# Optimization experiments

Hardware: AMD Instinct MI355X
Metric: run time of the kernel (lower is better)

Reference implementation:

```python
import math
import jax, jax.numpy as jnp
from jax import lax


D_MODEL = 1024
BATCH = 16
SEQ = 2048
DEPTH = 2
DEC_BATCH = 8
DEC_SEQ = 8192

D_PLE = 256
RW_HEADS = 8
RW_HEAD_DIM = 64
RW_WIDTH = RW_HEADS * RW_HEAD_DIM
W_LORA = 64
A_LORA = 64
RW_CONV_COLS = 3 * RW_WIDTH + 2 * W_LORA + A_LORA
DA_HEADS = 4
DA_QK_DIM = 64
DA_V_DIM = 2 * DA_QK_DIM
DA_WIDTH = DA_HEADS * DA_V_DIM
MIX_WIDTH = RW_WIDTH + DA_WIDTH
IN_COLS = RW_CONV_COLS + RW_WIDTH + 4 * DA_WIDTH
CONV_WIDTH = 3
Q_BLOCK = 128
NORM_EPS = 1e-6
LN_X_EPS = 64e-5
KK_EPS = 1e-12
ALIBI_MAX_BIAS = 8.0


def rmsnorm(x, g, eps=NORM_EPS):
    xf = x.astype(jnp.float32)
    y = xf * lax.rsqrt(jnp.mean(xf * xf, axis=-1, keepdims=True) + eps)
    return (y * g.astype(jnp.float32)).astype(x.dtype)


def centred_conv(x, w, b):
    pad = CONV_WIDTH // 2
    S = x.shape[1]
    xp = jnp.pad(x, ((0, 0), (pad, pad), (0, 0)))
    out = b
    for i in range(CONV_WIDTH):
        out = out + xp[:, i:i + S] * w[i]
    return out


def both_dirs(t):
    tm = jnp.moveaxis(t, 1, 0)
    return jnp.stack([tm, tm[::-1]], axis=1)


def rwkv7_mixer(c, w0, w_up, a0, a_up, k_k, k_a, r_k, ln_g, ln_b):
    f32 = jnp.float32
    B, S, _ = c.shape
    H, N = RW_HEADS, RW_HEAD_DIM
    o = 3 * RW_WIDTH
    r = c[..., :RW_WIDTH].astype(f32).reshape(B, S, H, N)
    k = c[..., RW_WIDTH:2 * RW_WIDTH].astype(f32).reshape(B, S, H, N)
    v = c[..., 2 * RW_WIDTH:o].astype(f32).reshape(B, S, H, N)
    zw = c[..., o:o + 2 * W_LORA].astype(f32).reshape(B, S, 2, W_LORA)
    za = c[..., o + 2 * W_LORA:].astype(f32)
    w_logit = w0.astype(f32) + jnp.einsum('bsdr,drc->bsdc', jnp.tanh(zw), w_up.astype(f32))
    decay = jnp.exp(-jnp.exp(-jax.nn.softplus(-w_logit) - 0.5)).reshape(B, S, 2, H, N)
    a = jax.nn.sigmoid(a0.astype(f32) + za @ a_up.astype(f32)).reshape(B, S, H, N)
    kk = k * k_k.astype(f32).reshape(H, N)
    kk = kk * lax.rsqrt(jnp.sum(kk * kk, axis=-1, keepdims=True) + KK_EPS)
    k = k * (1.0 + (a - 1.0) * k_a.astype(f32).reshape(H, N))
    dtm = jnp.moveaxis(decay, 1, 0)
    w_s = jnp.stack([dtm[:, :, 0], dtm[::-1, :, 1]], axis=1)
    xs = (both_dirs(r), w_s, both_dirs(k), both_dirs(v), both_dirs(-kk), both_dirs(kk * a))

    def step(state, inp):
        r_t, w_t, k_t, v_t, a_t, b_t = inp
        sa = jnp.einsum('dbhij,dbhj->dbhi', state, a_t)
        state = (state * w_t[..., None, :] + sa[..., :, None] * b_t[..., None, :]
                 + v_t[..., :, None] * k_t[..., None, :])
        y_t = jnp.einsum('dbhij,dbhj->dbhi', state, r_t)
        return state, y_t

    state0 = jnp.zeros((2, B, H, N, N), f32)
    _, ys = lax.scan(step, state0, xs)
    y = jnp.moveaxis(ys[:, 0] + ys[::-1, 1], 0, 1)
    mu = jnp.mean(y, axis=-1, keepdims=True)
    var = jnp.mean(jnp.square(y - mu), axis=-1, keepdims=True)
    y = ((y - mu) * lax.rsqrt(var + LN_X_EPS) * ln_g.astype(f32).reshape(H, N)
         + ln_b.astype(f32).reshape(H, N))
    bonus = jnp.sum(r * k * r_k.astype(f32), axis=-1, keepdims=True) * v
    return (y + bonus).reshape(B, S, RW_WIDTH)


def diff_attention_mixer(q, k, v, q_norm, k_norm, lam_vec, subln, lam_init):
    f32 = jnp.float32
    B, S, _ = q.shape
    H, d, dv = DA_HEADS, DA_QK_DIM, DA_V_DIM
    q = rmsnorm(q.reshape(B, S, H, 2, d), q_norm) * (d ** -0.5)
    k = rmsnorm(k.reshape(B, S, H, 2, d), k_norm)
    v = v.reshape(B, S, H, dv)
    lv = lam_vec.astype(f32)
    lam = jnp.exp(jnp.sum(lv[0] * lv[1])) - jnp.exp(jnp.sum(lv[2] * lv[3])) + lam_init
    slopes = 2.0 ** (-ALIBI_MAX_BIAS * jnp.arange(1, H + 1, dtype=f32) / H)
    nb = S // Q_BLOCK
    q_blocks = jnp.moveaxis(q.reshape(B, nb, Q_BLOCK, H, 2, d), 1, 0)
    starts = jnp.arange(nb, dtype=jnp.int32) * Q_BLOCK
    kpos = jnp.arange(S, dtype=jnp.int32)

    def attend(args):
        qb, q0 = args
        s = jnp.einsum('bqhmd,bkhmd->bhmqk', qb, k, preferred_element_type=f32)
        qpos = q0 + jnp.arange(Q_BLOCK, dtype=jnp.int32)
        dist = jnp.abs(qpos[:, None] - kpos[None, :]).astype(f32)
        s = s - slopes[None, :, None, None, None] * dist
        pr = jax.nn.softmax(s, axis=-1)
        att = pr[:, :, 0] - lam * pr[:, :, 1]
        return jnp.einsum('bhqk,bkhe->bqhe', att.astype(v.dtype), v)

    o = lax.map(attend, (q_blocks, starts))
    o = jnp.moveaxis(o, 0, 1).reshape(B, S, H, dv)
    o = rmsnorm(o, subln) * (1.0 - lam_init)
    return o.reshape(B, S, DA_WIDTH)


def hybrid_layer(h, p_i, lam_init, prm):
    u = rmsnorm(h, prm['norm_pre'])
    proj = u @ prm['w_in']
    o0 = RW_CONV_COLS
    o1 = o0 + RW_WIDTH
    o2 = o1 + DA_WIDTH
    o3 = o2 + DA_WIDTH
    o4 = o3 + DA_WIDTH
    c = centred_conv(proj[..., :o0], prm['rw_conv_w'], prm['rw_conv_b'])
    y_rw = rwkv7_mixer(c, prm['rw_w0'], prm['rw_w_up'], prm['rw_a0'], prm['rw_a_up'],
                       prm['rw_k_k'], prm['rw_k_a'], prm['rw_r_k'], prm['rw_ln_g'], prm['rw_ln_b'])
    y_rw = y_rw.astype(h.dtype) * jax.nn.silu(proj[..., o0:o1])
    y_da = diff_attention_mixer(proj[..., o1:o2], proj[..., o2:o3], proj[..., o3:o4],
                                prm['da_q_norm'], prm['da_k_norm'], prm['da_lambda'],
                                prm['da_subln'], lam_init)
    y_da = y_da.astype(h.dtype) * jax.nn.silu(proj[..., o4:])
    h = h + jnp.concatenate([y_rw, y_da], axis=-1) @ prm['w_out']
    e = rmsnorm(p_i @ prm['ple_proj'], prm['ple_norm'])
    gate = jax.nn.sigmoid(h @ prm['ple_gate_w'] + prm['ple_gate_b'])
    return h + gate * e


def run_trunk(x, p, params):
    h = x
    for i in range(DEPTH):
        prm = {name: arr[i] for name, arr in params.items()}
        lam_init = 0.8 - 0.6 * math.exp(-0.3 * i)
        h = hybrid_layer(h, p[i], lam_init, prm)
    return h


def setup_inputs(seed: int = 0) -> dict:
    key = jax.random.key(seed)
    ks = jax.random.split(key, 32)
    f32 = jnp.float32

    def nrm(k, shape, s):
        return s * jax.random.normal(k, shape, f32)

    return {
        'x_prompt': nrm(ks[0], (BATCH, SEQ, D_MODEL), 1.0),
        'x_sample': nrm(ks[1], (DEC_BATCH, DEC_SEQ, D_MODEL), 1.0),
        'p_prompt': nrm(ks[2], (DEPTH, BATCH, SEQ, D_PLE), 1.0),
        'p_sample': nrm(ks[3], (DEPTH, DEC_BATCH, DEC_SEQ, D_PLE), 1.0),
        'norm_pre': 1.0 + nrm(ks[4], (DEPTH, D_MODEL), 0.05),
        'w_in': nrm(ks[5], (DEPTH, D_MODEL, IN_COLS), D_MODEL ** -0.5),
        'w_out': nrm(ks[6], (DEPTH, MIX_WIDTH, D_MODEL), MIX_WIDTH ** -0.5),
        'rw_conv_w': jnp.array([0.25, 1.0, 0.25], f32)[None, :, None]
                     + nrm(ks[7], (DEPTH, CONV_WIDTH, RW_CONV_COLS), 0.05),
        'rw_conv_b': nrm(ks[8], (DEPTH, RW_CONV_COLS), 0.01),
        'rw_w0': nrm(ks[9], (DEPTH, 2, RW_WIDTH), 1.0) - 0.5,
        'rw_w_up': nrm(ks[10], (DEPTH, 2, W_LORA, RW_WIDTH), 0.5 * W_LORA ** -0.5),
        'rw_a0': nrm(ks[11], (DEPTH, RW_WIDTH), 0.1),
        'rw_a_up': nrm(ks[12], (DEPTH, A_LORA, RW_WIDTH), 0.5 * A_LORA ** -0.5),
        'rw_k_k': 0.85 + nrm(ks[13], (DEPTH, RW_WIDTH), 0.05),
        'rw_k_a': 1.0 + nrm(ks[14], (DEPTH, RW_WIDTH), 0.05),
        'rw_r_k': nrm(ks[15], (DEPTH, RW_HEADS, RW_HEAD_DIM), 0.1),
        'rw_ln_g': 1.0 + nrm(ks[16], (DEPTH, RW_WIDTH), 0.05),
        'rw_ln_b': nrm(ks[17], (DEPTH, RW_WIDTH), 0.01),
        'da_q_norm': 1.0 + nrm(ks[18], (DEPTH, 2, DA_QK_DIM), 0.05),
        'da_k_norm': 1.0 + nrm(ks[19], (DEPTH, 2, DA_QK_DIM), 0.05),
        'da_lambda': nrm(ks[20], (DEPTH, 4, DA_QK_DIM), 0.1),
        'da_subln': 1.0 + nrm(ks[21], (DEPTH, DA_V_DIM), 0.05),
        'ple_proj': nrm(ks[22], (DEPTH, D_PLE, D_MODEL), D_PLE ** -0.5),
        'ple_norm': 1.0 + nrm(ks[23], (DEPTH, D_MODEL), 0.05),
        'ple_gate_w': nrm(ks[24], (DEPTH, D_MODEL, D_MODEL), D_MODEL ** -0.5),
        'ple_gate_b': nrm(ks[25], (DEPTH, D_MODEL), 0.01),
    }


def reference(x_prompt, x_sample, p_prompt, p_sample, norm_pre, w_in, w_out,
              rw_conv_w, rw_conv_b, rw_w0, rw_w_up, rw_a0, rw_a_up, rw_k_k, rw_k_a, rw_r_k,
              rw_ln_g, rw_ln_b, da_q_norm, da_k_norm, da_lambda, da_subln,
              ple_proj, ple_norm, ple_gate_w, ple_gate_b):
    params = dict(norm_pre=norm_pre, w_in=w_in, w_out=w_out,
                  rw_conv_w=rw_conv_w, rw_conv_b=rw_conv_b, rw_w0=rw_w0, rw_w_up=rw_w_up,
                  rw_a0=rw_a0, rw_a_up=rw_a_up, rw_k_k=rw_k_k, rw_k_a=rw_k_a, rw_r_k=rw_r_k,
                  rw_ln_g=rw_ln_g, rw_ln_b=rw_ln_b, da_q_norm=da_q_norm, da_k_norm=da_k_norm,
                  da_lambda=da_lambda, da_subln=da_subln, ple_proj=ple_proj, ple_norm=ple_norm,
                  ple_gate_w=ple_gate_w, ple_gate_b=ple_gate_b)
    y_prompt = run_trunk(x_prompt, p_prompt, params)
    y_sample = run_trunk(x_sample, p_sample, params)
    return (y_prompt, y_sample)
```

## Files before the change

kernel.hip:

```cpp
#include <hip/hip_runtime.h>
#include <hip/hip_cooperative_groups.h>
#include <cstdio>
namespace cg = cooperative_groups;

#define DI __device__ __forceinline__
typedef __attribute__((ext_vector_type(8))) short bf16x8;
typedef __attribute__((ext_vector_type(16))) float f32x16;
typedef __attribute__((ext_vector_type(4))) float f32x4;
typedef __attribute__((ext_vector_type(2))) float f32x2;
typedef __attribute__((ext_vector_type(4))) unsigned u32x4;
typedef __attribute__((ext_vector_type(2))) unsigned u32x2;
typedef unsigned short bf16_t;
#define MFMA(a, b, c) __builtin_amdgcn_mfma_f32_32x32x16_bf16((a), (b), (c), 0, 0, 0)

constexpr int DM = 1024;
constexpr int NP = 16 * 2048;
constexpr int NS = 8 * 8192;
constexpr int NTOK = NP + NS;
constexpr int DPLE = 256;
constexpr int IN_COLS = 4288;
constexpr int NIN = 4352;
constexpr int CRW = 1792;
constexpr int GS = NS;
constexpr float LOG2E = 1.4426950408889634f;
// ... 113 lines not shown
  for (int tok = gw; tok < NTOK; tok += nw) {
    const float* hr = tok < NP ? h0 + (size_t)tok * DM : h1 + (size_t)(tok - NP) * DM;
    float ss = 0.f;
#pragma unroll
    for (int i = 0; i < 4; ++i) {
      f32x4 v = *(const f32x4*)(hr + i * 256 + lane * 4);
      ss += v[0] * v[0] + v[1] * v[1] + v[2] * v[2] + v[3] * v[3];
      u32x2 o = {pack2(v[0], v[1]), pack2(v[2], v[3])};
      *(u32x2*)(P.X + (size_t)tok * DM + i * 256 + lane * 4) = o;
    }
    for (int o = 32; o >= 1; o >>= 1) ss += __shfl_xor(ss, o);
    if (lane == 0) P.RS[tok] = rsqrtf(ss * (1.f / DM) + 1e-6f);
    const float* pr = tok < NP ? p0 + (size_t)tok * DPLE : p1 + (size_t)(tok - NP) * DPLE;
    f32x4 v = *(const f32x4*)(pr + lane * 4);
    u32x2 o = {pack2(v[0], v[1]), pack2(v[2], v[3])};
    *(u32x2*)(P.PB + (size_t)tok * DPLE + lane * 4) = o;
  }
}

constexpr int GSTR = 144;
constexpr int GA_BYTES = 256 * GSTR;
constexpr int GSTAGE = 2 * GA_BYTES;

DI void gemm_mainloop(const bf16_t* __restrict__ A, int lda, const bf16_t* __restrict__ Bw, int ldb, int K,
                      int m0, int n0, char* lds, f32x16 (&acc)[2][4]) {
  const int tid = opq(threadIdx.x), lane = tid & 63, w = tid >> 6, hh = lane >> 5, r = lane & 31;
  const int wm = w >> 1, wn = w & 1;
#pragma unroll
  for (int mi = 0; mi < 2; ++mi)
#pragma unroll
    for (int ni = 0; ni < 4; ++ni)
#pragma unroll
      for (int i = 0; i < 16; ++i) acc[mi][ni][i] = 0.f;
  const int lrow = tid >> 3, lkc = tid & 7;
  const bf16_t* ap = A + (size_t)(m0 + lrow) * lda + lkc * 8;
  const bf16_t* bp = Bw + (size_t)(n0 + lrow) * ldb + lkc * 8;
  const int nk = K >> 6;
  u32x4 ra[4], rb[4];
#pragma unroll
  for (int i = 0; i < 4; ++i) {
    ra[i] = *(const u32x4*)(ap + (size_t)(64 * i) * lda);
    rb[i] = *(const u32x4*)(bp + (size_t)(64 * i) * ldb);
  }
  __syncthreads();
#pragma unroll
  for (int i = 0; i < 4; ++i) {
    *(u32x4*)(lds + (lrow + 64 * i) * GSTR + lkc * 16) = ra[i];
    *(u32x4*)(lds + GA_BYTES + (lrow + 64 * i) * GSTR + lkc * 16) = rb[i];
  }
  __syncthreads();
  for (int kt = 0; kt < nk; ++kt) {
    const bool more = kt + 1 < nk;
    if (more) {
#pragma unroll
      for (int i = 0; i < 4; ++i) {
        ra[i] = *(const u32x4*)(ap + (size_t)(64 * i) * lda + (kt + 1) * 64);
        rb[i] = *(const u32x4*)(bp + (size_t)(64 * i) * ldb + (kt + 1) * 64);
      }
    }
    __builtin_amdgcn_sched_barrier(0);
    const char* sa = lds + (kt & 1) * GSTAGE + (wm * 64 + r) * GSTR + hh * 16;
    const char* sb = lds + (kt & 1) * GSTAGE + GA_BYTES + (wn * 128 + r) * GSTR + hh * 16;
    bf16x8 fa[2][2], fb[2][4];
#pragma unroll
    for (int mi = 0; mi < 2; ++mi) fa[0][mi] = *(const bf16x8*)(sa + mi * 32 * GSTR);
#pragma unroll
    for (int ni = 0; ni < 4; ++ni) fb[0][ni] = *(const bf16x8*)(sb + ni * 32 * GSTR);
#pragma unroll
    for (int ks = 0; ks < 4; ++ks) {
      if (ks < 3) {
#pragma unroll
        for (int mi = 0; mi < 2; ++mi) fa[(ks + 1) & 1][mi] = *(const bf16x8*)(sa + mi * 32 * GSTR + (ks + 1) * 32);
#pragma unroll
        for (int ni = 0; ni < 4; ++ni) fb[(ks + 1) & 1][ni] = *(const bf16x8*)(sb + ni * 32 * GSTR + (ks + 1) * 32);
      }
      __builtin_amdgcn_sched_barrier(0);
#pragma unroll
      for (int mi = 0; mi < 2; ++mi)
#pragma unroll
        for (int ni = 0; ni < 4; ++ni) acc[mi][ni] = MFMA(fb[ks & 1][ni], fa[ks & 1][mi], acc[mi][ni]);
      __builtin_amdgcn_sched_barrier(0);
    }
    if (more) {
      char* d = lds + ((kt + 1) & 1) * GSTAGE;
#pragma unroll
      for (int i = 0; i < 4; ++i) {
        *(u32x4*)(d + (lrow + 64 * i) * GSTR + lkc * 16) = ra[i];
        *(u32x4*)(d + GA_BYTES + (lrow + 64 * i) * GSTR + lkc * 16) = rb[i];
      }
    }
    __syncthreads();
  }
}

DI bool xcd_tile(int rd, int nM, int nN, int& mt, int& nt) {
  const int xcd = blockIdx.x & 7, j = blockIdx.x >> 3;
  const int u = (rd * 8 + xcd) * 32 + j;
  if (u >= nM * nN) return false;
  const int band = u / (8 * nN), rem = u % (8 * nN);
  nt = rem >> 3; mt = band * 8 + (rem & 7);
  return true;
}

DI void phase_inproj(const Params& P, int L, const Group& G, char* lds) {
  const int tid = opq(threadIdx.x), lane = tid & 63, w = tid >> 6, hh = lane >> 5, r = lane & 31;
  const int wm = w >> 1, wn = w & 1;
  const int nmt = G.ntok >> 8, ntile = nmt * 17;
  const bf16_t* A = P.X + (size_t)G.tok0 * DM;
  const bf16_t* Bw = P.WIN + (size_t)L * NIN * DM;
  for (int rd = 0; rd * 256 < ntile; ++rd) {
    int mt, nt;
    if (!xcd_tile(rd, nmt, 17, mt, nt)) continue;
    const int m0 = mt << 8, n0 = nt << 8;
    f32x16 acc[2][4];
    gemm_mainloop(A, DM, Bw, DM, DM, m0, n0, lds, acc);
    const int colw = n0 + wn * 128 + 4 * hh;
    if (nt < 7) {
#pragma unroll
      for (int mi = 0; mi < 2; ++mi) {
        const int row = m0 + wm * 64 + mi * 32 + r;
        const float rsv = P.RS[G.tok0 + row];
        bf16_t* dst = P.CR + (size_t)row * CRW + colw;
#pragma unroll
        for (int ni = 0; ni < 4; ++ni)
#pragma unroll
          for (int q4 = 0; q4 < 4; ++q4) {
            u32x2 o = {pack2(acc[mi][ni][4 * q4] * rsv, acc[mi][ni][4 * q4 + 1] * rsv),
                       pack2(acc[mi][ni][4 * q4 + 2] * rsv, acc[mi][ni][4 * q4 + 3] * rsv)};
            *(u32x2*)(dst + ni * 32 + q4 * 8) = o;
          }
      }
    } else if (nt < 9 || nt >= 15) {
      bf16_t* dbase = nt < 9 ? P.GRW : P.GDA;
      const int c0 = colw - (nt < 9 ? 1792 : 3840);
#pragma unroll
      for (int mi = 0; mi < 2; ++mi) {
        const int row = m0 + wm * 64 + mi * 32 + r;
        const float rsv = P.RS[G.tok0 + row];
        bf16_t* dst = dbase + (size_t)row * 512 + c0;
#pragma unroll
        for (int ni = 0; ni < 4; ++ni)
#pragma unroll
          for (int q4 = 0; q4 < 4; ++q4) {
            u32x2 o = {pack2(siluf_(acc[mi][ni][4 * q4] * rsv), siluf_(acc[mi][ni][4 * q4 + 1] * rsv)),
                       pack2(siluf_(acc[mi][ni][4 * q4 + 2] * rsv), siluf_(acc[mi][ni][4 * q4 + 3] * rsv))};
            *(u32x2*)(dst + ni * 32 + q4 * 8) = o;
          }
      }
    } else if (nt < 13) {
      const bool isq = nt < 11;
      bf16_t* dbase = isq ? P.Q : P.KB;
      const int c0 = colw - (isq ? 2304 : 2816);
      const float* g = (isq ? P.q_norm : P.k_norm) + L * 128 + 4 * hh;
      const float osc = isq ? 0.125f * LOG2E : 1.f;
#pragma unroll
      for (int mi = 0; mi < 2; ++mi) {
        const int row = m0 + wm * 64 + mi * 32 + r;
        const float rsv = P.RS[G.tok0 + row];
        bf16_t* dst = dbase + (size_t)row * 512 + c0;
#pragma unroll
        for (int gi = 0; gi < 2; ++gi) {
          float ss = 0.f;
#pragma unroll
          for (int t2 = 0; t2 < 2; ++t2)
#pragma unroll
            for (int i = 0; i < 16; ++i) { const float v = acc[mi][2 * gi + t2][i] * rsv; ss += v * v; }
          ss += __shfl_xor(ss, 32);
          const float sc = rsqrtf(ss * (1.f / 64.f) + 1e-6f) * rsv * osc;
#pragma unroll
          for (int t2 = 0; t2 < 2; ++t2)
#pragma unroll
            for (int q4 = 0; q4 < 4; ++q4) {
              const f32x4 gv = *(const f32x4*)(g + gi * 64 + t2 * 32 + q4 * 8);
              u32x2 o = {pack2(acc[mi][2 * gi + t2][4 * q4] * sc * gv[0], acc[mi][2 * gi + t2][4 * q4 + 1] * sc * gv[1]),
                         pack2(acc[mi][2 * gi + t2][4 * q4 + 2] * sc * gv[2], acc[mi][2 * gi + t2][4 * q4 + 3] * sc * gv[3])};
              *(u32x2*)(dst + (2 * gi + t2) * 32 + q4 * 8) = o;
            }
        }
      }
    } else {
      const int hd = (n0 + wn * 128 - 3328) >> 7;
      const int row0 = m0 + wm * 64;
      const int b = row0 / G.S, s0 = row0 % G.S;
#pragma unroll
      for (int mi = 0; mi < 2; ++mi) {
        const int s = s0 + mi * 32 + r;
        const float rsv = P.RS[G.tok0 + b * G.S + s];
        bf16_t* dst = P.VT + ((size_t)((b * 4 + hd) * 128 + 4 * hh)) * G.S + s;
        const size_t Sz = (size_t)G.S;
#pragma unroll
        for (int ni = 0; ni < 4; ++ni)
#pragma unroll
          for (int q4 = 0; q4 < 4; ++q4) {
            bf16_t* pq = dst + (size_t)(ni * 32 + 8 * q4) * Sz;
            pq[0] = f2bf(acc[mi][ni][4 * q4] * rsv);
            pq[Sz] = f2bf(acc[mi][ni][4 * q4 + 1] * rsv);
            pq[2 * Sz] = f2bf(acc[mi][ni][4 * q4 + 2] * rsv);
            pq[3 * Sz] = f2bf(acc[mi][ni][4 * q4 + 3] * rsv);
            __builtin_amdgcn_sched_barrier(0);
          }
      }
    }
  }
}

DI void phase_outproj(const Params& P, int L, char* lds) {
  const int tid = opq(threadIdx.x), lane = tid & 63, w = tid >> 6, hh = lane >> 5, r = lane & 31;
  const int wm = w >> 1, wn = w & 1;
  const float* h0 = L == 0 ? P.x_prompt : P.out;
  const float* h1 = L == 0 ? P.x_sample : P.out + (size_t)NP * DM;
  const int nmt = NTOK >> 8, ntile = nmt * 4;
  for (int rd2 = 0; rd2 * 256 < 2 * ntile; ++rd2) {
    const bool isE = rd2 * 256 >= ntile;
    int mt, nt;
    if (!xcd_tile(isE ? rd2 - ntile / 256 : rd2, nmt, 4, mt, nt)) continue;
    const int m0 = mt << 8, n0 = nt << 8;
    const int colw = n0 + wn * 128 + 4 * hh;
    f32x16 acc[2][4];
    if (!isE) {
      gemm_mainloop(P.X, DM, P.WOUT + (size_t)L * DM * DM, DM, DM, m0, n0, lds, acc);
#pragma unroll
      for (int mi = 0; mi < 2; ++mi) {
        const int row = m0 + wm * 64 + mi * 32 + r;
        const float* hr = (row < NP ? h0 + (size_t)row * DM : h1 + (size_t)(row - NP) * DM) + colw;
        float* op = P.out + (size_t)row * DM + colw;
        bf16_t* rp = P.R1 + (size_t)row * DM + colw;
#pragma unroll
        for (int ni = 0; ni < 4; ++ni)
#pragma unroll
          for (int q4 = 0; q4 < 4; ++q4) {
            f32x4 hv = *(const f32x4*)(hr + ni * 32 + q4 * 8);
            hv[0] += acc[mi][ni][4 * q4]; hv[1] += acc[mi][ni][4 * q4 + 1];
            hv[2] += acc[mi][ni][4 * q4 + 2]; hv[3] += acc[mi][ni][4 * q4 + 3];
            *(f32x4*)(op + ni * 32 + q4 * 8) = hv;
            u32x2 o = {pack2(hv[0], hv[1]), pack2(hv[2], hv[3])};
            *(u32x2*)(rp + ni * 32 + q4 * 8) = o;
          }
      }
    } else {
      gemm_mainloop(P.PB, DPLE, P.WPLE + (size_t)L * DM * DPLE, DPLE, DPLE, m0, n0, lds, acc);
#pragma unroll
      for (int mi = 0; mi < 2; ++mi) {
        const int row = m0 + wm * 64 + mi * 32 + r;
        bf16_t* rp = P.R2 + (size_t)row * DM + colw;
        float ss = 0.f;
#pragma unroll
        for (int ni = 0; ni < 4; ++ni)
#pragma unroll
          for (int q4 = 0; q4 < 4; ++q4) {
            const float v0 = acc[mi][ni][4 * q4], v1 = acc[mi][ni][4 * q4 + 1], v2 = acc[mi][ni][4 * q4 + 2], v3 = acc[mi][ni][4 * q4 + 3];
            ss += v0 * v0 + v1 * v1 + v2 * v2 + v3 * v3;
            u32x2 o = {pack2(v0, v1), pack2(v2, v3)};
            *(u32x2*)(rp + ni * 32 + q4 * 8) = o;
          }
        ss += __shfl_xor(ss, 32);
        if (hh == 0) P.EPART[(size_t)(nt * 2 + wn) * NTOK + row] = ss;
      }
    }
  }
}

DI void phase_gate(const Params& P, int L, char* lds) {
  const int tid = opq(threadIdx.x), lane = tid & 63, w = tid >> 6, hh = lane >> 5, r = lane & 31;
  const int wm = w >> 1, wn = w & 1;
  const int nmt = NTOK >> 8, ntile = nmt * 4;
  for (int rd = 0; rd * 256 < ntile; ++rd) {
    int mt, nt;
    if (!xcd_tile(rd, nmt, 4, mt, nt)) continue;
    const int m0 = mt << 8, n0 = nt << 8;
    const int colw = n0 + wn * 128 + 4 * hh;
    f32x16 acc[2][4];
    gemm_mainloop(P.R1, DM, P.WGATE + (size_t)L * DM * DM, DM, DM, m0, n0, lds, acc);
    const float* gbp = P.gate_b + L * DM + colw;
    const float* pnp = P.ple_norm + L * DM + colw;
#pragma unroll
    for (int mi = 0; mi < 2; ++mi) {
      const int row = m0 + wm * 64 + mi * 32 + r;
      float es = 0.f;
#pragma unroll
      for (int j = 0; j < 8; ++j) es += P.EPART[(size_t)j * NTOK + row];
      const float rse = rsqrtf(es * (1.f / DM) + 1e-6f);
      float* op = P.out + (size_t)row * DM + colw;
      const bf16_t* ep = P.R2 + (size_t)row * DM + colw;
#pragma unroll
      for (int ni = 0; ni < 4; ++ni)
#pragma unroll
        for (int q4 = 0; q4 < 4; ++q4) {
          const int co = ni * 32 + q4 * 8;
          const f32x4 gb = *(const f32x4*)(gbp + co), pn = *(const f32x4*)(pnp + co);
          const u32x2 ev = *(const u32x2*)(ep + co);
          f32x4 hv = *(const f32x4*)(op + co);
          hv[0] += sigmoidf_(acc[mi][ni][4 * q4] + gb[0]) * (bflo(ev[0]) * rse * pn[0]);
          hv[1] += sigmoidf_(acc[mi][ni][4 * q4 + 1] + gb[1]) * (bfhi(ev[0]) * rse * pn[1]);
          hv[2] += sigmoidf_(acc[mi][ni][4 * q4 + 2] + gb[2]) * (bflo(ev[1]) * rse * pn[2]);
          hv[3] += sigmoidf_(acc[mi][ni][4 * q4 + 3] + gb[3]) * (bfhi(ev[1]) * rse * pn[3]);
          *(f32x4*)(op + co) = hv;
        }
    }
  }
}

constexpr int TC = 32;
constexpr int CB_OP = TC * 64 * 4;
constexpr int CB_BYTES = 6 * CB_OP + 128;
constexpr int PW_BYTES = 10 * 640 + 2 * 8 * 144;
constexpr int PW_BASE = 2 * CB_BYTES;

template <int N> DI void red64v(float (&x)[N]) {
#pragma unroll
  for (int i = 0; i < N; ++i) x[i] += dppf<0xB1>(x[i]);
#pragma unroll
  for (int i = 0; i < N; ++i) x[i] += dppf<0x4E>(x[i]);
#pragma unroll
  for (int i = 0; i < N; ++i) x[i] += dppf<0x141>(x[i]);
#pragma unroll
  for (int i = 0; i < N; ++i) x[i] += dppf<0x140>(x[i]);
#pragma unroll
  for (int i = 0; i < N; ++i) x[i] += __shfl_xor(x[i], 16);
#pragma unroll
  for (int i = 0; i < N; ++i) x[i] += __shfl_xor(x[i], 32);
}

struct ScanOps { f32x4 w0, w1, a0, a1, b0, b1, k0, k1, r0, r1; f32x2 v; };

DI ScanOps scan_load(const float* __restrict__ ob, int s, int coff, int row0) {
  ScanOps o;
  const float* p = ob + s * 64 + coff;
  o.w0 = *(const f32x4*)(p);                 o.w1 = *(const f32x4*)(p + 4);
  o.a0 = *(const f32x4*)(p + TC * 64);       o.a1 = *(const f32x4*)(p + TC * 64 + 4);
  o.b0 = *(const f32x4*)(p + 2 * TC * 64);   o.b1 = *(const f32x4*)(p + 2 * TC * 64 + 4);
  o.k0 = *(const f32x4*)(p + 3 * TC * 64);   o.k1 = *(const f32x4*)(p + 3 * TC * 64 + 4);
  o.r0 = *(const f32x4*)(p + 4 * TC * 64);   o.r1 = *(const f32x4*)(p + 4 * TC * 64 + 4);
  o.v = *(const f32x2*)(ob + 5 * TC * 64 + s * 64 + row0);
  return o;
}

DI f32x2 lo2(f32x4 x) { return f32x2{x[0], x[1]}; }
DI f32x2 hi2(f32x4 x) { return f32x2{x[2], x[3]}; }

DI f32x2 scan_step(f32x2 (&st)[2][4], const ScanOps& o) {
  const f32x2 a[4] = {lo2(o.a0), hi2(o.a0), lo2(o.a1), hi2(o.a1)};
  const f32x2 wv[4] = {lo2(o.w0), hi2(o.w0), lo2(o.w1), hi2(o.w1)};
  const f32x2 bv[4] = {lo2(o.b0), hi2(o.b0), lo2(o.b1), hi2(o.b1)};
  const f32x2 kv[4] = {lo2(o.k0), hi2(o.k0), lo2(o.k1), hi2(o.k1)};
  const f32x2 rv[4] = {lo2(o.r0), hi2(o.r0), lo2(o.r1), hi2(o.r1)};
  f32x2 y;
#pragma unroll
  for (int rr = 0; rr < 2; ++rr) {
    f32x2 p = st[rr][0] * a[0];
    p = st[rr][1] * a[1] + p; p = st[rr][2] * a[2] + p; p = st[rr][3] * a[3] + p;
    const float sa = red8(p[0] + p[1]);
    const f32x2 sa2 = {sa, sa};
    const f32x2 v2 = {o.v[rr], o.v[rr]};
    f32x2 q = {0.f, 0.f};
#pragma unroll
    for (int j = 0; j < 4; ++j) {
      f32x2 x = st[rr][j] * wv[j];
      x = sa2 * bv[j] + x;
      x = v2 * kv[j] + x;
      st[rr][j] = x;
      q = x * rv[j] + q;
    }
    y[rr] = red8(q[0] + q[1]);
  }
  return y;
}

DI void scan_task(const Params& P, int L_, const Group& G, int task, char* lds) {
  const int L = opqs(__builtin_amdgcn_readfirstlane(L_));
  const int tid = opq(threadIdx.x), lane = tid & 63, w = tid >> 6;
  const int dir = task & 1, b = task >> 4, hd = (task >> 1) & 7;
  const int S = G.S, nc = S / TC;
  const int sg = dir ? -1 : 1;
  const bf16_t* crb = P.CR + (size_t)b * S * CRW;

  const int srow0 = (w & 3) * 16 + (lane >> 3) * 2, scs = lane & 7;
  f32x2 st[2][4];
#pragma unroll
  for (int rr = 0; rr < 2; ++rr)
#pragma unroll
    for (int j = 0; j < 4; ++j) st[rr][j] = f32x2{0.f, 0.f};

  const int pw = w & 3, ec = lane, hh = lane >> 5, r = lane & 31;
  char* pwb = lds + PW_BASE + pw * PW_BYTES;
  const int ch = hd * 64 + ec;
  const float c_kk = P.k_k[L * 512 + ch], c_ka = P.k_a[L * 512 + ch], c_rk = P.r_k[L * 512 + ch];
  const float* cw = P.conv_w + (size_t)L * 3 * 1728;
  const float* cb = P.conv_b + (size_t)L * 1728;
  const bf16_t* wsrcW = P.WUPT + (size_t)(L * 2 + dir) * 512 * 64 + (size_t)(hd * 64 + r) * 64 + hh * 8;
  const bf16_t* wsrcA = P.AUPT + (size_t)L * 512 * 64 + (size_t)(hd * 64 + r) * 64 + hh * 8;
  const float* w0p = P.w0 + (size_t)(L * 2 + dir) * 512 + hd * 64 + r;
  const float* a0p = P.a0 + (size_t)L * 512 + hd * 64 + r;

  auto prepare = [&](int cc, char* cbuf) {
    float* oW = (float*)cbuf; float* oA = (float*)(cbuf + CB_OP); float* oB = (float*)(cbuf + 2 * CB_OP);
    float* oK = (float*)(cbuf + 3 * CB_OP); float* oR = (float*)(cbuf + 4 * CB_OP); float* oV = (float*)(cbuf + 5 * CB_OP);
    float* oBon = (float*)(cbuf + 6 * CB_OP);
    const int ln = opq(lane);
    const int tbase = dir ? S - cc * TC - 8 * pw - 9 : cc * TC + 8 * pw - 1;
    {
      u32x4 rv[7];
#pragma unroll
      for (int it = 0; it < 7; ++it) {
        int id = ln + it * 64;
        id = id < 400 ? id : 399;
        const int rr = id / 40, cc8 = id % 40, q = cc8 >> 3, c8 = (cc8 & 7) * 8;
        const int tok = tbase + rr;
        const bool ok = tok >= 0 && tok < S;
        const int tokc = tok < 0 ? 0 : (tok >= S ? S - 1 : tok);
        const int col = (q == 0 ? hd * 64 : q == 1 ? 512 + hd * 64 : q == 2 ? 1024 + hd * 64 : q == 3 ? 1536 + dir * 64 : 1664) + c8;
        const u32x4 v = *(const u32x4*)(crb + (size_t)tokc * CRW + col);
        const u32x4 z = {0u, 0u, 0u, 0u};
        rv[it] = ok ? v : z;
      }
#pragma unroll
      for (int it = 0; it < 7; ++it) {
        int id = ln + it * 64;
        id = id < 400 ? id : 399;
        *(u32x4*)(pwb + (id / 40) * 640 + (id % 40) * 16) = rv[it];
      }
    }
    asm volatile("" ::: "memory");
    float cwp[5], cwc[5], cwn[5], cbb[5];
#pragma unroll
    for (int q = 0; q < 5; ++q) {
      const int cqq = (q == 0 ? hd * 64 : q == 1 ? 512 + hd * 64 : q == 2 ? 1024 + hd * 64 : q == 3 ? 1536 + dir * 64 : 1664) + ln;
      const float w0 = cw[cqq], w1 = cw[1728 + cqq], w2 = cw[2 * 1728 + cqq];
      cwp[q] = dir ? w2 : w0; cwc[q] = w1; cwn[q] = dir ? w0 : w2; cbb[q] = cb[cqq];
    }
    bf16x8 lf[2][2][4];
#pragma unroll
    for (int nb = 0; nb < 2; ++nb)
#pragma unroll
      for (int ks = 0; ks < 4; ++ks) {
        lf[0][nb][ks] = *(const bf16x8*)(wsrcW + nb * 32 * 64 + ks * 16);
        lf[1][nb][ks] = *(const bf16x8*)(wsrcA + nb * 32 * 64 + ks * 16);
      }
    const bf16_t* raw = (const bf16_t*)pwb;
    bf16_t* zt = (bf16_t*)(pwb + 6400); bf16_t* za = (bf16_t*)(pwb + 6400 + 8 * 144);
    float kreg[8];
#pragma unroll
    for (int hf = 0; hf < 2; ++hf) {
      float xr[6][5];
#pragma unroll
      for (int j = 0; j < 6; ++j) {
        const int vi = hf * 4 + j - 1;
        const int jj = dir ? 8 - vi : vi + 1;
#pragma unroll
        for (int q = 0; q < 5; ++q) xr[j][q] = bf2f(raw[jj * 320 + q * 64 + ln]);
      }
#pragma unroll
      for (int i = 0; i < 4; ++i) {
        float v[5];
#pragma unroll
        for (int q = 0; q < 5; ++q) v[q] = cbb[q] + cwp[q] * xr[i][q] + cwc[q] * xr[i + 1][q] + cwn[q] * xr[i + 2][q];
        const int ti = hf * 4 + i, s = 8 * pw + ti;
        oR[s * 64 + ln] = v[0];
        kreg[ti] = v[1];
        oV[s * 64 + ln] = v[2];
        zt[ti * 72 + ln] = f2bf(tanhf_(v[3]));
        za[ti * 72 + ln] = f2bf(v[4]);
      }
    }
    asm volatile("" ::: "memory");
    {
      const char* az = (const char*)zt + (r & 7) * 144 + hh * 16;
      const char* aa = (const char*)za + (r & 7) * 144 + hh * 16;
#pragma unroll
      for (int nb = 0; nb < 2; ++nb) {
        f32x16 accw, acca;
#pragma unroll
        for (int i = 0; i < 16; ++i) { accw[i] = 0.f; acca[i] = 0.f; }
#pragma unroll
        for (int ks = 0; ks < 4; ++ks) {
          const bf16x8 fz = *(const bf16x8*)(az + ks * 32);
          const bf16x8 fa = *(const bf16x8*)(aa + ks * 32);
          accw = MFMA(fz, lf[0][nb][ks], accw);
          acca = MFMA(fa, lf[1][nb][ks], acca);
        }
        const float w0v = w0p[nb * 32], a0v = a0p[nb * 32];
#pragma unroll
        for (int i = 0; i < 4; ++i) {
          const int s = 8 * pw + 4 * hh + i;
          oW[s * 64 + nb * 32 + r] = __expf(-0.6065306597126334f * sigmoidf_(w0v + accw[i]));
          oA[s * 64 + nb * 32 + r] = sigmoidf_(a0v + acca[i]);
        }
      }
    }
    asm volatile("" ::: "memory");
    {
      float ag[8], kk[8], ss[8], km[8], bn[8];
#pragma unroll
      for (int i = 0; i < 8; ++i) {
        const int s = 8 * pw + i;
        ag[i] = oA[s * 64 + ln];
        kk[i] = kreg[i] * c_kk;
        ss[i] = kk[i] * kk[i];
        km[i] = kreg[i] * (1.f + (ag[i] - 1.f) * c_ka);
        bn[i] = oR[s * 64 + ln] * km[i] * c_rk;
      }
      red64v<8>(ss);
      red64v<8>(bn);
#pragma unroll
      for (int i = 0; i < 8; ++i) {
        const int s = 8 * pw + i;
        const float kn = kk[i] * rsqrtf(ss[i] + 1e-12f);
        oK[s * 64 + ln] = km[i];
        oA[s * 64 + ln] = -kn;
        oB[s * 64 + ln] = kn * ag[i];
        if (ln == 0) oBon[s] = bn[i];
      }
    }
  };

  __syncthreads();
  if (w >= 4) prepare(0, lds);
  __syncthreads();

  for (int c = 0; c < nc; ++c) {
    char* cbuf = lds + (c & 1) * CB_BYTES;
    if (w < 4) {
      const float* sb = (const float*)cbuf;
      const float* oBon = (const float*)(cbuf + 6 * CB_OP);
      ScanOps cur = scan_load(sb, 0, scs * 8, srow0);
#pragma unroll 1
      for (int s8 = 0; s8 < TC; s8 += 8) {
        f32x2 ykeep = {0.f, 0.f};
#pragma unroll
        for (int u = 0; u < 8; ++u) {
          const int s = s8 + u;
          const ScanOps nxt = scan_load(sb, s + 1 < TC ? s + 1 : s, scs * 8, srow0);
          const f32x2 y = scan_step(st, cur);
          if (u == scs) ykeep = y;
          cur = nxt;
        }
        const int s = s8 + scs;
        const int ts = dir ? S - 1 - (c * TC + s) : c * TC + s;
        const size_t lt = (size_t)b * S + ts;
        const unsigned yv = pack2(ykeep[0], ykeep[1]);
        if (dir == 0) {
          *(unsigned*)(P.X + ((size_t)G.tok0 + lt) * DM + hd * 64 + srow0) = yv;
          const float bon = oBon[s];
          const f32x2 vv = *(const f32x2*)(sb + 5 * TC * 64 + s * 64 + srow0);
          *(unsigned*)(P.BV + lt * 512 + hd * 64 + srow0) = pack2(bon * vv[0], bon * vv[1]);
        } else {
          *(unsigned*)(P.YB + lt * 512 + hd * 64 + srow0) = yv;
        }
      }
    } else if (c + 1 < nc) {
      prepare(c + 1, lds + ((c + 1) & 1) * CB_BYTES);
    }
    __syncthreads();
  }
}

DI void phase_rwkv_final(const Params& P, int L, const Group& G) {
  const int tidp = opq(threadIdx.x);
  const int lane = tidp & 63;
  const int gw = blockIdx.x * (NTHREADS / 64) + (tidp >> 6), nw = gridDim.x * (NTHREADS / 64);
  const f32x4 g0 = *(const f32x4*)(P.ln_g + L * 512 + lane * 8), g1 = *(const f32x4*)(P.ln_g + L * 512 + lane * 8 + 4);
  const f32x4 b0 = *(const f32x4*)(P.ln_b + L * 512 + lane * 8), b1 = *(const f32x4*)(P.ln_b + L * 512 + lane * 8 + 4);
  const float lg[8] = {g0[0], g0[1], g0[2], g0[3], g1[0], g1[1], g1[2], g1[3]};
  const float lb[8] = {b0[0], b0[1], b0[2], b0[3], b1[0], b1[1], b1[2], b1[3]};
  for (int lt = gw; lt < G.ntok; lt += nw) {
    bf16_t* xp = P.X + ((size_t)G.tok0 + lt) * DM + lane * 8;
    const u32x4 yf = *(const u32x4*)xp;
    const u32x4 yb = *(const u32x4*)(P.YB + (size_t)lt * 512 + lane * 8);
    const u32x4 bv = *(const u32x4*)(P.BV + (size_t)lt * 512 + lane * 8);
    const u32x4 gt = *(const u32x4*)(P.GRW + (size_t)lt * 512 + lane * 8);
    float y[8];
    float sum = 0.f;
#pragma unroll
    for (int j = 0; j < 4; ++j) {
      y[2 * j] = bflo(yf[j]) + bflo(yb[j]); y[2 * j + 1] = bfhi(yf[j]) + bfhi(yb[j]);
      sum += y[2 * j] + y[2 * j + 1];
    }
    const float mu = red8(sum) * (1.f / 64.f);
    float vs = 0.f;
#pragma unroll
    for (int j = 0; j < 8; ++j) { y[j] -= mu; vs += y[j] * y[j]; }
    const float rstd = rsqrtf(red8(vs) * (1.f / 64.f) + 64e-5f);
    u32x4 o;
#pragma unroll
    for (int j = 0; j < 4; ++j) {
      const float o0 = (y[2 * j] * rstd * lg[2 * j] + lb[2 * j] + bflo(bv[j])) * bflo(gt[j]);
      const float o1 = (y[2 * j + 1] * rstd * lg[2 * j + 1] + lb[2 * j + 1] + bfhi(bv[j])) * bfhi(gt[j]);
      o[j] = pack2(o0, o1);
    }
    *(u32x4*)xp = o;
  }
}

constexpr int AT_K = 64 * GSTR;
constexpr int AT_STAGE = 2 * AT_K + 128 * GSTR;

DI void attn_item(const Params& P, int L_, const Group& G, int item, char* lds) {
  const int L = opqs(__builtin_amdgcn_readfirstlane(L_));
  const int tid = opq(threadIdx.x), lane = tid & 63, w = tid >> 6, hh = lane >> 5, r = lane & 31;
  const int S = G.S, nqb = S >> 7;
  const int qblk = item % nqb, bh = item / nqb, hd = bh & 3, b = bh >> 2;
  const int map = w & 1, qb = w >> 1;
  const int q0 = qblk * 128 + qb * 32;
  const size_t ltq = (size_t)b * S + q0 + r;
  bf16x8 qf[4];
  {
    const bf16_t* qp = P.Q + ltq * 512 + hd * 128 + map * 64 + hh * 8;
#pragma unroll
    for (int ks = 0; ks < 4; ++ks) qf[ks] = *(const bf16x8*)(qp + ks * 16);
  }
  f32x16 o[4];
#pragma unroll
  for (int d = 0; d < 4; ++d)
#pragma unroll
    for (int i = 0; i < 16; ++i) o[d][i] = 0.f;
  f32x16 accl;
#pragma unroll
  for (int i = 0; i < 16; ++i) accl[i] = 0.f;
  const float slope2 = exp2f(-2.f * (float)(hd + 1)) * LOG2E;
  float so[16];
#pragma unroll
  for (int i = 0; i < 16; ++i) so[i] = slope2 * (float)(16 * (i >> 3) + (i & 7));
  bf16x8 ones;
#pragma unroll
  for (int j = 0; j < 8; ++j) ones[j] = (short)0x3F80;
  const float lam = P.consts[L * 4 + 0], C2 = P.consts[L * 4 + 1], lam_init = P.consts[L * 4 + 2];
  const float qposf = (float)(q0 + r);
  const int Dz = (int)ceilf(150.f / slope2);
  const int Q0 = qblk * 128;
  const int tlo = (Q0 - 63 - Dz) < 0 ? 0 : (Q0 - 63 - Dz) / 64 + 1;
  const int thx = min(S >> 6, (Q0 + 127 + Dz + 63) / 64);
  const int nt = thx - tlo;
  const int lrow = tid >> 3, lck = tid & 7;
  const bf16_t* k0p = P.KB + ((size_t)b * S + tlo * 64 + lrow) * 512 + hd * 128 + lck * 8;
  const bf16_t* v0p = P.VT + ((size_t)((b * 4 + hd) * 128 + lrow)) * S + tlo * 64 + lck * 8;
  u32x4 ra0, ra1, ra2, ra3, rb0, rb1, rb2, rb3;
  auto ldtile = [&](int tt, u32x4& x0, u32x4& x1, u32x4& x2, u32x4& x3) {
    const int tc = tt < nt ? tt : nt - 1;
    x0 = *(const u32x4*)(k0p + (size_t)tc * 64 * 512); x1 = *(const u32x4*)(k0p + (size_t)tc * 64 * 512 + 64);
    x2 = *(const u32x4*)(v0p + tc * 64); x3 = *(const u32x4*)(v0p + (size_t)64 * S + tc * 64);
  };
  auto sttile = [&](int slot, const u32x4& x0, const u32x4& x1, const u32x4& x2, const u32x4& x3) {
    char* d = lds + slot * AT_STAGE;
    *(u32x4*)(d + lrow * GSTR + lck * 16) = x0;
    *(u32x4*)(d + AT_K + lrow * GSTR + lck * 16) = x1;
    *(u32x4*)(d + 2 * AT_K + lrow * GSTR + lck * 16) = x2;
    *(u32x4*)(d + 2 * AT_K + (lrow + 64) * GSTR + lck * 16) = x3;
  };
  ldtile(0, ra0, ra1, ra2, ra3);
  ldtile(1, rb0, rb1, rb2, rb3);
  __syncthreads();
  sttile(0, ra0, ra1, ra2, ra3);
  ldtile(2, ra0, ra1, ra2, ra3);
  __syncthreads();
  const int krow = (r & ~12) | ((r & 4) << 1) | ((r & 8) >> 1);
  auto compute = [&](int t) {
    const char* kbuf = lds + (t & 1) * AT_STAGE + map * AT_K;
    const char* vbuf = lds + (t & 1) * AT_STAGE + 2 * AT_K;
    f32x16 s0, s1;
    const int kt0 = (tlo + t) * 64;
    const float base = (float)(kt0 + 8 * hh) - qposf;
    if (kt0 + 63 < q0) {
      const float bl = fmaf(slope2, base, -C2), bl2 = bl + 32.f * slope2;
#pragma unroll
      for (int i = 0; i < 16; ++i) { s0[i] = bl + so[i]; s1[i] = bl2 + so[i]; }
    } else if (kt0 > q0 + 31) {
      const float br = fmaf(-slope2, base, -C2), br2 = br - 32.f * slope2;
#pragma unroll
      for (int i = 0; i < 16; ++i) { s0[i] = br - so[i]; s1[i] = br2 - so[i]; }
    } else {
#pragma unroll
      for (int i = 0; i < 16; ++i) {
        const float d0 = base + (float)(16 * (i >> 3) + (i & 7));
        s0[i] = fmaf(fabsf(d0), -slope2, -C2);
        s1[i] = fmaf(fabsf(d0 + 32.f), -slope2, -C2);
      }
    }
#pragma unroll
    for (int ks = 0; ks < 4; ++ks) {
      const bf16x8 a0 = *(const bf16x8*)(kbuf + krow * GSTR + ks * 32 + hh * 16);
      const bf16x8 a1 = *(const bf16x8*)(kbuf + (32 + krow) * GSTR + ks * 32 + hh * 16);
      s0 = MFMA(a0, qf[ks], s0);
      s1 = MFMA(a1, qf[ks], s1);
    }
    bf16x8 pf[4];
    {
      u32x4 pk[4];
#pragma unroll
      for (int i = 0; i < 16; i += 2) {
        const float e0 = __builtin_amdgcn_exp2f(s0[i]), e1 = __builtin_amdgcn_exp2f(s0[i + 1]);
        const float e2 = __builtin_amdgcn_exp2f(s1[i]), e3 = __builtin_amdgcn_exp2f(s1[i + 1]);
        pk[i >> 3][(i & 7) >> 1] = pack2(e0, e1);
        pk[2 + (i >> 3)][(i & 7) >> 1] = pack2(e2, e3);
      }
#pragma unroll
      for (int j = 0; j < 4; ++j) pf[j] = __builtin_bit_cast(bf16x8, pk[j]);
    }
#pragma unroll
    for (int j = 0; j < 4; ++j) accl = MFMA(ones, pf[j], accl);
#pragma unroll
    for (int dvb = 0; dvb < 4; ++dvb)
#pragma unroll
      for (int j = 0; j < 4; ++j) {
        const bf16x8 va = *(const bf16x8*)(vbuf + (dvb * 32 + r) * GSTR + (16 * j + 8 * hh) * 2);
        o[dvb] = MFMA(va, pf[j], o[dvb]);
      }
  };
  for (int t = 0; t < nt; t += 2) {
    compute(t);
    sttile(1, rb0, rb1, rb2, rb3);
    __builtin_amdgcn_sched_barrier(0);
    ldtile(t + 3, rb0, rb1, rb2, rb3);
    __builtin_amdgcn_sched_barrier(0);
    __syncthreads();
    if (t + 1 >= nt) break;
    compute(t + 1);
    sttile(0, ra0, ra1, ra2, ra3);
    __builtin_amdgcn_sched_barrier(0);
    ldtile(t + 4, ra0, ra1, ra2, ra3);
    __builtin_amdgcn_sched_barrier(0);
    __syncthreads();
  }
  const float linv = 1.f / accl[0];
  float* comb = (float*)lds;
  if (map == 1) {
#pragma unroll
    for (int dvb = 0; dvb < 4; ++dvb)
#pragma unroll
      for (int i = 0; i < 16; ++i) comb[(qb * 64 + dvb * 16 + i) * 64 + lane] = o[dvb][i] * linv;
  }
  __syncthreads();
  if (map == 0) {
    float ss = 0.f;
#pragma unroll
    for (int dvb = 0; dvb < 4; ++dvb)
#pragma unroll
      for (int i = 0; i < 16; ++i) {
        const float v = o[dvb][i] * linv - lam * comb[(qb * 64 + dvb * 16 + i) * 64 + lane];
        o[dvb][i] = v; ss += v * v;
      }
    ss += __shfl_xor(ss, 32);
    const float sc = rsqrtf(ss * (1.f / 128.f) + 1e-6f) * (1.f - lam_init);
    const bf16_t* gp = P.GDA + ltq * 512 + hd * 128;
    bf16_t* yp = P.X + ((size_t)G.tok0 + ltq) * DM + 512 + hd * 128;
    const float* sl = P.subln + L * 128;
#pragma unroll
    for (int dvb = 0; dvb < 4; ++dvb)
#pragma unroll
      for (int q4 = 0; q4 < 4; ++q4) {
        const int dv = dvb * 32 + 8 * q4 + 4 * hh;
        const u32x2 g = *(const u32x2*)(gp + dv);
        const f32x4 s4 = *(const f32x4*)(sl + dv);
        u32x2 ov = {pack2(o[dvb][4 * q4] * sc * s4[0] * bflo(g[0]), o[dvb][4 * q4 + 1] * sc * s4[1] * bfhi(g[0])),
                    pack2(o[dvb][4 * q4 + 2] * sc * s4[2] * bflo(g[1]), o[dvb][4 * q4 + 3] * sc * s4[3] * bfhi(g[1]))};
        *(u32x2*)(yp + dv) = ov;
      }
  }
}

DI void phase_mixers(const Params& P, int L, const Group& G, int* ctr, char* lds, int* s_item, int mode = 0) {
  const int nscan = mode == 2 ? 0 : G.B * 16;
  const int nattn = mode == 1 ? 0 : G.B * 4 * (G.S >> 7);
  const int total = nscan + nattn;
  for (;;) {
    __syncthreads();
    if (threadIdx.x == 0) *s_item = atomicAdd(ctr, 1);
    __syncthreads();
    const int it = *s_item;
    if (it >= total) break;
    if (it < nscan) scan_task(P, L, G, it, lds);
    else attn_item(P, L, G, it - nscan, lds);
  }
}

__global__ void __launch_bounds__(NTHREADS) fwd_megakernel(Params P) {
  __shared__ __attribute__((aligned(16))) char lds[LDS_BYTES];
  __shared__ int s_item;
  cg::grid_group grid = cg::this_grid();
  phase_weights(P, lds);
  for (int ph = 0; ph < 18; ++ph) {
    const int L = ph / 9, k = ph % 9;
    const int g = (k >= 4 && k <= 6) ? 1 : 0;
    Group G;
    G.tok0 = g ? NP : 0; G.B = g ? 8 : 16; G.S = g ? 8192 : 2048; G.ntok = g ? NS : NP;
#ifdef PROBE_SCAN
    if (k == 2 || k == 5) { phase_mixers(P, L, G, P.ctr + 64 + (L * 2 + g) * 16, lds, &s_item, 1); grid.sync(); }
#endif
#ifdef PROBE_ATTN
    if (k == 2 || k == 5) { phase_mixers(P, L, G, P.ctr + 128 + (L * 2 + g) * 16, lds, &s_item, 2); grid.sync(); }
#endif
#ifdef PROBE_INPROJ
    if (k == 1 || k == 4) { phase_inproj(P, L, G, lds); grid.sync(); }
#endif
    if (k == 0) phase_prep(P, L);
    else if (k == 1 || k == 4) phase_inproj(P, L, G, lds);
    else if (k == 2 || k == 5) phase_mixers(P, L, G, P.ctr + (L * 2 + g) * 16, lds, &s_item);
    else if (k == 3 || k == 6) phase_rwkv_final(P, L, G);
    else if (k == 7) phase_outproj(P, L, lds);
    else phase_gate(P, L, lds);
    grid.sync();
  }
}

extern "C" void kernel_launch(void* const* d_in, const int* in_sizes, int n_in, void* d_out, int out_size, void* d_ws,
                              size_t ws_size, hipStream_t stream) {
  Params P{};
  const float* const* in = (const float* const*)d_in;
  P.x_prompt = in[0]; P.x_sample = in[1]; P.p_prompt = in[2]; P.p_sample = in[3];
  P.norm_pre = in[4]; P.w_in = in[5]; P.w_out = in[6]; P.conv_w = in[7]; P.conv_b = in[8];
  P.w0 = in[9]; P.w_up = in[10]; P.a0 = in[11]; P.a_up = in[12]; P.k_k = in[13]; P.k_a = in[14];
  P.r_k = in[15]; P.ln_g = in[16]; P.ln_b = in[17]; P.q_norm = in[18]; P.k_norm = in[19];
  P.lam_vec = in[20]; P.subln = in[21]; P.ple_proj = in[22]; P.ple_norm = in[23];
  P.gate_w = in[24]; P.gate_b = in[25];
  P.out = (float*)d_out;
  char* ws = (char*)d_ws;
  size_t off = 0;
  auto take = [&](size_t bytes) { char* p = ws + off; off += (bytes + 255) & ~(size_t)255; return p; };
  P.ctr = (int*)take(1024);
  P.consts = (float*)take(1024);
  P.X = (bf16_t*)take((size_t)NTOK * DM * 2);
  P.PB = (bf16_t*)take((size_t)NTOK * DPLE * 2);
  P.RS = (float*)take((size_t)NTOK * 4);
  P.WIN = (bf16_t*)take((size_t)2 * NIN * DM * 2);
  P.WOUT = (bf16_t*)take((size_t)2 * DM * DM * 2);
  P.WPLE = (bf16_t*)take((size_t)2 * DM * DPLE * 2);
  P.WGATE = (bf16_t*)take((size_t)2 * DM * DM * 2);
  P.WUPT = (bf16_t*)take((size_t)4 * 512 * 64 * 2);
  P.AUPT = (bf16_t*)take((size_t)2 * 512 * 64 * 2);
  P.CR = (bf16_t*)take((size_t)GS * CRW * 2);
  P.GRW = (bf16_t*)take((size_t)GS * 512 * 2);
  P.Q = (bf16_t*)take((size_t)GS * 512 * 2);
  P.KB = (bf16_t*)take((size_t)GS * 512 * 2);
  P.VT = (bf16_t*)take((size_t)GS * 512 * 2);
  P.GDA = (bf16_t*)take((size_t)GS * 512 * 2);
  P.YB = (bf16_t*)take((size_t)GS * 512 * 2);
  P.BV = (bf16_t*)take((size_t)GS * 512 * 2);
  P.R1 = P.CR;
  P.R2 = P.GRW;
// ... 18 lines not shown
```

Before: 12.27 ms.

## Fold per-step decay into rescaled scan operands with per-8-step state renormalization

Removes the per-step elementwise decay multiply from the serial RWKV7 state recurrence. Decay is folded into the a, b, k and r operands through a cumulative product that resets every 8 steps, and the state is rescaled by the accumulated decay once per 8-step block. This cuts the serial scan's LDS loads and multiplies per step, at the cost of extra prepare-side arithmetic and LDS space. The reciprocal of the cumulative decay product can lose precision or overflow when decays are small.

```diff
diff --git a/kernel.hip b/kernel.hip
--- a/kernel.hip
+++ b/kernel.hip
@@ -439,7 +439,7 @@
 
 constexpr int TC = 32;
 constexpr int CB_OP = TC * 64 * 4;
-constexpr int CB_BYTES = 6 * CB_OP + 128;
+constexpr int CB_BYTES = 6 * CB_OP + 128 + 1024;
 constexpr int PW_BYTES = 10 * 640 + 2 * 8 * 144;
 constexpr int PW_BASE = 2 * CB_BYTES;
 
@@ -458,12 +458,11 @@
   for (int i = 0; i < N; ++i) x[i] += __shfl_xor(x[i], 32);
 }
 
-struct ScanOps { f32x4 w0, w1, a0, a1, b0, b1, k0, k1, r0, r1; f32x2 v; };
+struct ScanOps { f32x4 a0, a1, b0, b1, k0, k1, r0, r1; f32x2 v; };
 
 DI ScanOps scan_load(const float* __restrict__ ob, int s, int coff, int row0) {
   ScanOps o;
   const float* p = ob + s * 64 + coff;
-  o.w0 = *(const f32x4*)(p);                 o.w1 = *(const f32x4*)(p + 4);
   o.a0 = *(const f32x4*)(p + TC * 64);       o.a1 = *(const f32x4*)(p + TC * 64 + 4);
   o.b0 = *(const f32x4*)(p + 2 * TC * 64);   o.b1 = *(const f32x4*)(p + 2 * TC * 64 + 4);
   o.k0 = *(const f32x4*)(p + 3 * TC * 64);   o.k1 = *(const f32x4*)(p + 3 * TC * 64 + 4);
@@ -477,7 +476,6 @@
 
 DI f32x2 scan_step(f32x2 (&st)[2][4], const ScanOps& o) {
   const f32x2 a[4] = {lo2(o.a0), hi2(o.a0), lo2(o.a1), hi2(o.a1)};
-  const f32x2 wv[4] = {lo2(o.w0), hi2(o.w0), lo2(o.w1), hi2(o.w1)};
   const f32x2 bv[4] = {lo2(o.b0), hi2(o.b0), lo2(o.b1), hi2(o.b1)};
   const f32x2 kv[4] = {lo2(o.k0), hi2(o.k0), lo2(o.k1), hi2(o.k1)};
   const f32x2 rv[4] = {lo2(o.r0), hi2(o.r0), lo2(o.r1), hi2(o.r1)};
@@ -492,8 +490,7 @@
     f32x2 q = {0.f, 0.f};
 #pragma unroll
     for (int j = 0; j < 4; ++j) {
-      f32x2 x = st[rr][j] * wv[j];
-      x = sa2 * bv[j] + x;
+      f32x2 x = sa2 * bv[j] + st[rr][j];
       x = v2 * kv[j] + x;
       st[rr][j] = x;
       q = x * rv[j] + q;
@@ -638,15 +635,21 @@
       }
       red64v<8>(ss);
       red64v<8>(bn);
+      float g = 1.f;
 #pragma unroll
       for (int i = 0; i < 8; ++i) {
         const int s = 8 * pw + i;
         const float kn = kk[i] * rsqrtf(ss[i] + 1e-12f);
-        oK[s * 64 + ln] = km[i];
-        oA[s * 64 + ln] = -kn;
-        oB[s * 64 + ln] = kn * ag[i];
+        const float gprev = g;
+        g *= oW[s * 64 + ln];
+        const float ginv = __builtin_amdgcn_rcpf(g);
+        oK[s * 64 + ln] = km[i] * ginv;
+        oA[s * 64 + ln] = -kn * gprev;
+        oB[s * 64 + ln] = kn * ag[i] * ginv;
+        oR[s * 64 + ln] = oR[s * 64 + ln] * g;
         if (ln == 0) oBon[s] = bn[i];
       }
+      ((float*)(cbuf + 6 * CB_OP + 128))[pw * 64 + ln] = g;
     }
   };
 
@@ -670,6 +673,15 @@
           const f32x2 y = scan_step(st, cur);
           if (u == scs) ykeep = y;
           cur = nxt;
+        }
+        {
+          const float* g8 = (const float*)(cbuf + 6 * CB_OP + 128) + (s8 >> 3) * 64 + scs * 8;
+          const f32x4 ga = *(const f32x4*)g8, gb = *(const f32x4*)(g8 + 4);
+          const f32x2 gg[4] = {lo2(ga), hi2(ga), lo2(gb), hi2(gb)};
+#pragma unroll
+          for (int rr = 0; rr < 2; ++rr)
+#pragma unroll
+            for (int j = 0; j < 4; ++j) st[rr][j] = st[rr][j] * gg[j];
         }
         const int s = s8 + scs;
         const int ts = dir ? S - 1 - (c * TC + s) : c * TC + s;
```

After: 12.06 ms. No clear change (-1.7%).
